# Optimization experiments

Hardware: AMD Instinct MI355X
Metric: run time of the kernel (lower is better)

Reference implementation:

```python
import jax, jax.numpy as jnp
from jax import lax

D_MODEL = 1024
BATCH = 2
SEQ = 8192
DEPTH = 2
DEC_BATCH = 32
DEC_SEQ = 32

A_HEADS = 8
A_HEAD_DIM = 64
DA = A_HEADS * A_HEAD_DIM
W_LORA = 64
A_LORA = 64
V_LORA = 32
G_LORA = 160
RWKV_COLS = 3 * DA + W_LORA + A_LORA + G_LORA
B_HEADS = 4
B_KEY_DIM = 128
B_VAL_DIM = 128
BK = B_HEADS * B_KEY_DIM
DB = B_HEADS * B_VAL_DIM
HGRN_COLS = 2 * BK + 2 * DB
GATE_COLS = 2 * D_MODEL
P_TOTAL = RWKV_COLS + HGRN_COLS + GATE_COLS
D_FF = 4 * D_MODEL
HGRN_BLOCK = 16
RMS_EPS = 1e-6
GN_EPS = 64e-5


def rmsnorm(x, w):
    xf = x.astype(jnp.float32)
    y = xf * lax.rsqrt(jnp.mean(xf * xf, axis=-1, keepdims=True) + RMS_EPS)
    return (y * w.astype(jnp.float32)).astype(x.dtype)


def rwkv7_recurrence(r, w, k, v, a, b, s0):
    f32 = jnp.float32
    xs = tuple(jnp.moveaxis(t.astype(f32), 1, 0) for t in (r, w, k, v, a, b))

    def step(s, inp):
        r_t, w_t, k_t, v_t, a_t, b_t = inp
        sa = jnp.einsum('bhvk,bhk->bhv', s, a_t)
        s = s * w_t[:, :, None, :] + sa[..., None] * b_t[:, :, None, :] + v_t[..., None] * k_t[:, :, None, :]
        return s, jnp.einsum('bhvk,bhk->bhv', s, r_t)

    s, ys = lax.scan(step, s0.astype(f32), xs)
    return jnp.moveaxis(ys, 0, 1), s


def hgrn2_chunked(q, k, v, logf, s0):
    f32 = jnp.float32
    bsz, t_len, n_h, _ = q.shape
    v_dim = v.shape[-1]
    pad = (-t_len) % HGRN_BLOCK

    def prep(t):
        t = jnp.pad(t.astype(f32), ((0, 0), (0, pad), (0, 0), (0, 0)))
        t = t.reshape(bsz, -1, HGRN_BLOCK, n_h, t.shape[-1])
        return jnp.transpose(t, (1, 0, 3, 2, 4))

    mask = jnp.tril(jnp.ones((HGRN_BLOCK, HGRN_BLOCK), dtype=bool))[:, :, None]

    def step(s, inp):
        qc, kc, vc, gc = inp
        g_cum = jnp.cumsum(gc, axis=2)
        diff = g_cum[:, :, :, None, :] - g_cum[:, :, None, :, :]
        decay = jnp.exp(jnp.where(mask, diff, -jnp.inf))
        att = jnp.einsum('bhtk,bhtsk,bhsk->bhts', qc, decay, kc)
        o = jnp.einsum('bhtk,bhkv->bhtv', qc * jnp.exp(g_cum), s) + jnp.einsum('bhts,bhsv->bhtv', att, vc)
        g_last = g_cum[:, :, -1:, :]
        s = jnp.exp(g_last[:, :, 0, :])[..., None] * s + jnp.einsum('bhsk,bhsv->bhkv', kc * jnp.exp(g_last - g_cum), vc)
        return s, o

    s, o = lax.scan(step, s0.astype(f32), (prep(q), prep(k), prep(v), prep(logf)))
    o = jnp.transpose(o, (1, 0, 3, 2, 4)).reshape(bsz, -1, n_h, v_dim)[:, :t_len]
    return o, s


def token_mixer(h, l, lb, shift_prev, s_rwkv, s_hgrn, v_first, p):
    f32 = jnp.float32
    bsz, t_len, _ = h.shape
    proj = h @ p['w_in'][l]
    rw = proj[..., :RWKV_COLS]
    hg = proj[..., RWKV_COLS:RWKV_COLS + HGRN_COLS]
    gates = jax.nn.sigmoid(proj[..., RWKV_COLS + HGRN_COLS:])

    prev = jnp.concatenate([shift_prev[:, None, :].astype(rw.dtype), rw[:, :-1]], axis=1)
    rw_mix = rw + (prev - rw) * p['rwkv_mu'][l]
    r, k, v, wl, al, gl = jnp.split(rw_mix, [DA, 2 * DA, 3 * DA, 3 * DA + W_LORA, 3 * DA + W_LORA + A_LORA], axis=-1)
    w_raw = (p['rwkv_w0'][l] + jnp.tanh(wl) @ p['rwkv_w2'][l]).astype(f32)
    decay = jnp.exp(-jnp.exp(-jax.nn.softplus(-w_raw) - 0.5))
    a = jax.nn.sigmoid((p['rwkv_a0'][l] + al @ p['rwkv_a2'][l]).astype(f32))
    g = jax.nn.sigmoid(gl) @ p['rwkv_g2'][l]
    if l == 0:
        v_first = v
    else:
        vg = jax.nn.sigmoid(p['rwkv_v0'][l - 1] + (v @ p['rwkv_vres_w1'][l - 1]) @ p['rwkv_vres_w2'][l - 1])
        v = v + (v_first - v) * vg

    def heads(t):
        return t.reshape(bsz, t_len, A_HEADS, A_HEAD_DIM).astype(f32)

    r_h, v_h, a_h, w_h = heads(r), heads(v), heads(a), heads(decay)
    kk = heads(k * p['rwkv_k_k'][l])
    kk = kk * lax.rsqrt(jnp.maximum(jnp.sum(kk * kk, axis=-1, keepdims=True), 1e-24))
    k_a = p['rwkv_k_a'][l].astype(f32).reshape(A_HEADS, A_HEAD_DIM)
    k_h = heads(k) * (1.0 + (a_h - 1.0) * k_a)
    y, s_rwkv_new = rwkv7_recurrence(r_h, w_h, k_h, v_h, -kk, kk * a_h, s_rwkv)
    g_mean = jnp.mean(y, axis=-1, keepdims=True)
    g_var = jnp.mean(jnp.square(y - g_mean), axis=-1, keepdims=True)
    y = (y - g_mean) * lax.rsqrt(g_var + GN_EPS) * p['rwkv_ln_w'][l].astype(f32).reshape(A_HEADS, A_HEAD_DIM) \
        + p['rwkv_ln_b'][l].astype(f32).reshape(A_HEADS, A_HEAD_DIM)
    y = y + jnp.sum(r_h * k_h * p['rwkv_r_k'][l].astype(f32), axis=-1, keepdims=True) * v_h
    y_a = (y.reshape(bsz, t_len, DA).astype(h.dtype) * g) @ p['w_out_a'][l]

    q, fz, i_in, og = jnp.split(hg, [BK, 2 * BK, 2 * BK + DB], axis=-1)
    f = lb + (1.0 - lb) * jax.nn.sigmoid(fz.astype(f32))

    def bheads(t, d):
        return t.reshape(bsz, t_len, B_HEADS, d)

    o, s_hgrn_new = hgrn2_chunked(bheads(jax.nn.silu(q), B_KEY_DIM), bheads(1.0 - f, B_KEY_DIM),
                                  bheads(i_in, B_VAL_DIM), bheads(jnp.log(f), B_KEY_DIM), s_hgrn)
    o = o * lax.rsqrt(jnp.mean(o * o, axis=-1, keepdims=True) + RMS_EPS)
    o = o.reshape(bsz, t_len, DB).astype(h.dtype) * p['hgrn_norm_w'][l] * jax.nn.silu(og)
    y_b = o @ p['w_out_b'][l]

    mix = (gates[..., :D_MODEL] * y_a + gates[..., D_MODEL:] * y_b) @ p['w_out'][l]
    return mix, v_first, rw[:, -1], s_rwkv_new.astype(h.dtype), s_hgrn_new.astype(h.dtype)


def trunk(x, state_shift, state_rwkv, state_hgrn, p):
    lb_soft = jax.nn.softmax(p['hgrn_lb_logits'].astype(jnp.float32), axis=0)
    lb_all = jnp.cumsum(lb_soft, axis=0) - lb_soft[0]
    v_first = None
    shifts, rwkv_states, hgrn_states = [], [], []
    for l in range(DEPTH):
        h = rmsnorm(x, p['norm_mix'][l])
        mix, v_first, sh, sa, sb = token_mixer(h, l, lb_all[l], state_shift[l], state_rwkv[l], state_hgrn[l], v_first, p)
        x = x + mix
        h = rmsnorm(x, p['norm_ffn'][l])
        x = x + jnp.square(jax.nn.relu(h @ p['w_ffn_up'][l])) @ p['w_ffn_down'][l]
        shifts.append(sh)
        rwkv_states.append(sa)
        hgrn_states.append(sb)
    y = rmsnorm(x, p['norm_final'])
    return y, jnp.stack(shifts), jnp.stack(rwkv_states), jnp.stack(hgrn_states)


def setup_inputs(seed: int = 0) -> dict:
    key = jax.random.key(seed)
    ks = iter(jax.random.split(key, 40))
    f32 = jnp.float32

    def nrm(shape, scale):
        return jax.random.normal(next(ks), shape, f32) * scale

    def gain(shape):
        return 1.0 + nrm(shape, 0.02)

    return {
        'x_prompt': nrm((BATCH, SEQ, D_MODEL), 1.0),
        'x_sample': nrm((DEC_BATCH, DEC_SEQ, D_MODEL), 1.0),
        'state_shift': nrm((DEPTH, DEC_BATCH, RWKV_COLS), 1.0),
        'state_rwkv': nrm((DEPTH, DEC_BATCH, A_HEADS, A_HEAD_DIM, A_HEAD_DIM), 0.2),
        'state_hgrn': nrm((DEPTH, DEC_BATCH, B_HEADS, B_KEY_DIM, B_VAL_DIM), 0.5),
        'norm_mix': gain((DEPTH, D_MODEL)),
        'w_in': nrm((DEPTH, D_MODEL, P_TOTAL), D_MODEL ** -0.5),
        'rwkv_mu': jax.random.uniform(next(ks), (DEPTH, RWKV_COLS), f32, 0.2, 0.8),
        'rwkv_w0': jax.random.uniform(next(ks), (DEPTH, DA), f32, -6.0, 1.0),
        'rwkv_w2': nrm((DEPTH, W_LORA, DA), 0.1 * W_LORA ** -0.5),
        'rwkv_a0': nrm((DEPTH, DA), 0.1),
        'rwkv_a2': nrm((DEPTH, A_LORA, DA), 0.1 * A_LORA ** -0.5),
        'rwkv_g2': nrm((DEPTH, G_LORA, DA), G_LORA ** -0.5),
        'rwkv_v0': 1.0 + nrm((DEPTH - 1, DA), 0.1),
        'rwkv_vres_w1': nrm((DEPTH - 1, DA, V_LORA), DA ** -0.5),
        'rwkv_vres_w2': nrm((DEPTH - 1, V_LORA, DA), 0.1 * V_LORA ** -0.5),
        'rwkv_k_k': 0.85 + nrm((DEPTH, DA), 0.02),
        'rwkv_k_a': gain((DEPTH, DA)),
        'rwkv_r_k': nrm((DEPTH, A_HEADS, A_HEAD_DIM), 0.1),
        'rwkv_ln_w': gain((DEPTH, DA)),
        'rwkv_ln_b': nrm((DEPTH, DA), 0.02),
        'hgrn_lb_logits': nrm((DEPTH, BK), 0.1),
        'hgrn_norm_w': gain((DEPTH, DB)),
        'w_out_a': nrm((DEPTH, DA, D_MODEL), DA ** -0.5),
        'w_out_b': nrm((DEPTH, DB, D_MODEL), DB ** -0.5),
        'w_out': nrm((DEPTH, D_MODEL, D_MODEL), D_MODEL ** -0.5),
        'norm_ffn': gain((DEPTH, D_MODEL)),
        'w_ffn_up': nrm((DEPTH, D_MODEL, D_FF), D_MODEL ** -0.5),
        'w_ffn_down': nrm((DEPTH, D_FF, D_MODEL), D_FF ** -0.5),
        'norm_final': gain((D_MODEL,)),
    }


def reference(x_prompt, x_sample, state_shift, state_rwkv, state_hgrn, norm_mix, w_in, rwkv_mu, rwkv_w0, rwkv_w2,
              rwkv_a0, rwkv_a2, rwkv_g2, rwkv_v0, rwkv_vres_w1, rwkv_vres_w2, rwkv_k_k, rwkv_k_a, rwkv_r_k,
              rwkv_ln_w, rwkv_ln_b, hgrn_lb_logits, hgrn_norm_w, w_out_a, w_out_b, w_out, norm_ffn, w_ffn_up,
              w_ffn_down, norm_final):
    p = dict(norm_mix=norm_mix, w_in=w_in, rwkv_mu=rwkv_mu, rwkv_w0=rwkv_w0, rwkv_w2=rwkv_w2, rwkv_a0=rwkv_a0,
             rwkv_a2=rwkv_a2, rwkv_g2=rwkv_g2, rwkv_v0=rwkv_v0, rwkv_vres_w1=rwkv_vres_w1,
             rwkv_vres_w2=rwkv_vres_w2, rwkv_k_k=rwkv_k_k, rwkv_k_a=rwkv_k_a, rwkv_r_k=rwkv_r_k,
             rwkv_ln_w=rwkv_ln_w, rwkv_ln_b=rwkv_ln_b, hgrn_lb_logits=hgrn_lb_logits, hgrn_norm_w=hgrn_norm_w,
             w_out_a=w_out_a, w_out_b=w_out_b, w_out=w_out, norm_ffn=norm_ffn, w_ffn_up=w_ffn_up,
             w_ffn_down=w_ffn_down, norm_final=norm_final)
    dt = x_prompt.dtype
    bp = x_prompt.shape[0]
    zero_shift = jnp.zeros((DEPTH, bp, RWKV_COLS), dt)
    zero_rwkv = jnp.zeros((DEPTH, bp, A_HEADS, A_HEAD_DIM, A_HEAD_DIM), dt)
    zero_hgrn = jnp.zeros((DEPTH, bp, B_HEADS, B_KEY_DIM, B_VAL_DIM), dt)
    y_prompt, shift_p, rwkv_p, hgrn_p = trunk(x_prompt, zero_shift, zero_rwkv, zero_hgrn, p)
    y_sample, shift_s, rwkv_s, hgrn_s = trunk(x_sample, state_shift, state_rwkv, state_hgrn, p)
    return (y_prompt, y_sample, shift_p, rwkv_p, hgrn_p, shift_s, rwkv_s, hgrn_s)
```

## Files before the change

kernel.hip:

```cpp
#include <hip/hip_runtime.h>
#include <hip/hip_cooperative_groups.h>
#include <cstdio>
namespace cg = cooperative_groups;
#define VRES 1
namespace pg8 {
#define PG8_LAS __attribute__((address_space(3)))
typedef unsigned short bf16_t;
typedef short bf16x8 __attribute__((ext_vector_type(8)));
typedef float f32x4 __attribute__((ext_vector_type(4)));
typedef unsigned u32x4 __attribute__((ext_vector_type(4)));
constexpr int BM = 256, BK = 64, HALF = 128, HTB = HALF * BK * 2  , STAGE_BYTES = 8 * HTB, NXCD = 8, WGM = 8;

__host__ __device__ __forceinline__ int lds_byte(int r, int c) { const int st = (r >> 4) * 2 + (c >> 5), rr = r & 15, cc = c & 31, ob = rr * 64 + cc * 2; return st * 1024 + (ob ^ (((ob >> 9) & 1) << 5)); }
__host__ __device__ __forceinline__ void stage_rc(int b, int& R, int& C) { const int st = b / 1024, sb = b % 1024, swz = sb ^ (((sb >> 9) & 1) << 5); R = (st >> 1) * 16 + swz / 64; C = (st & 1) * 32 + (swz % 64) / 2; }
__host__ __device__ __forceinline__ int perm32(int rho) { const int n = rho >> 4, i = rho & 15; return 8 * (i >> 2) + 4 * n + (i & 3); }

struct Unit { int pm, pn; };
struct Gemm { const bf16_t* A; const bf16_t* Bt; int M, N, K, ld; };

struct StaticOrder {
    int nM, nN, nwg, G, c;
    __host__ __device__ void init(int M, int N, int G_, int c_) { nM = M / BM; nN = N / BM; nwg = nM * nN; G = G_; c = c_; }
    __host__ __device__ bool next(int i, Unit& u) const {
        const long L = (long)i * G + c; if (L >= nwg) return false;
// ... 254 lines not shown
                    const size_t off = (size_t)row * 1024 + col0 + bj * 128;
                    const u32x4 tv = *(const u32x4*)(Tm + off);
                    u32x4 pv = (u32x4){0u, 0u, 0u, 0u};
                    if (ACC) pv = *(const u32x4*)(M + off);
                    const f32x4 a0 = acc[ai][bj][m][0] * s, a1 = acc[ai][bj][m][1] * s;
                    float o[8];
                    o[0] = sigm(a0[0]) * lo16(tv.x); o[1] = sigm(a0[1]) * hi16(tv.x); o[2] = sigm(a0[2]) * lo16(tv.y); o[3] = sigm(a0[3]) * hi16(tv.y);
                    o[4] = sigm(a1[0]) * lo16(tv.z); o[5] = sigm(a1[1]) * hi16(tv.z); o[6] = sigm(a1[2]) * lo16(tv.w); o[7] = sigm(a1[3]) * hi16(tv.w);
                    if (ACC) { o[0] += lo16(pv.x); o[1] += hi16(pv.x); o[2] += lo16(pv.y); o[3] += hi16(pv.y); o[4] += lo16(pv.z); o[5] += hi16(pv.z); o[6] += lo16(pv.w); o[7] += hi16(pv.w); }
                    u32x4 w; w.x = cvt_pk_bf16(o[0], o[1]); w.y = cvt_pk_bf16(o[2], o[3]); w.z = cvt_pk_bf16(o[4], o[5]); w.w = cvt_pk_bf16(o[6], o[7]);
                    *(u32x4*)(M + off) = w; } }
    }
};
struct EpiResid {
    static constexpr bool PERM = false, AFTER_DRAIN = false;
    float* X; bf16_t* XB; float* rowss_out; const float* Xp0; const float* Xs0;
    __device__ __forceinline__ void operator()(const f32x4 (&acc)[2][2][4][2], const pg8::Unit& u, int wr, int wc, int fr, int fq) const {
        const int row0 = u.pm * 256 + wr * 64 + fr, col0 = u.pn * 256 + wc * 32 + 4 * fq;
#pragma unroll
        for (int ai = 0; ai < 2; ++ai)
#pragma unroll
            for (int m = 0; m < 4; ++m) {
                const int row = row0 + ai * 128 + m * 16;
                float* xp = X + (size_t)row * 1024 + col0; bf16_t* bp = XB + (size_t)row * 1024 + col0;
                const float* xi = Xp0 ? (row < T_P ? Xp0 + (size_t)row * 1024 + col0 : Xs0 + (size_t)(row - T_P) * 1024 + col0) : xp;
                float ss = 0.f;
#pragma unroll
                for (int bj = 0; bj < 2; ++bj)
#pragma unroll
                    for (int n = 0; n < 2; ++n) {
                        f32x4 xv = *(const f32x4*)(xi + bj * 128 + n * 16) + acc[ai][bj][m][n];
                        *(f32x4*)(xp + bj * 128 + n * 16) = xv;
                        ss += (xv[0] * xv[0] + xv[1] * xv[1]) + (xv[2] * xv[2] + xv[3] * xv[3]);
                        u32x2 w; w.x = cvt_pk_bf16(xv[0], xv[1]); w.y = cvt_pk_bf16(xv[2], xv[3]);
                        *(u32x2*)(bp + bj * 128 + n * 16) = w; }
                ss += __shfl_xor(ss, 16); ss += __shfl_xor(ss, 32);
                if (fq == 0) atomicAdd(rowss_out + row, ss); }
    }
};
template <class Epi> __device__ __forceinline__ void run_gemm(LAS unsigned char* lds, const bf16_t* A, const bf16_t* Bt, int N, int K, const Epi& E) {
    pg8::StaticOrder S; S.init(T_ALL, N, (int)gridDim.x, bidx());
    pg8::Gemm g; g.A = A; g.Bt = Bt; g.M = T_ALL; g.N = N; g.K = K; g.ld = K;
    pg8::gemm_phase<Epi, pg8::StaticOrder, false>(lds, g, S, E, nullptr);
}


// ... 9 lines not shown
#pragma unroll
        for (int ai = 0; ai < 2; ++ai)
#pragma unroll
            for (int m = 0; m < 4; ++m) { float* xp = PART + (size_t)(row0 + ai * 128 + m * 16) * 1024 + col0;
#pragma unroll
                for (int bj = 0; bj < 2; ++bj)
#pragma unroll
                    for (int n = 0; n < 2; ++n) *(f32x4*)(xp + bj * 128 + n * 16) = acc[ai][bj][m][n]; }
    }
};
constexpr size_t OFF_PART = OFF_B + 4 * SLOT;
__device__ __forceinline__ void run_ffn_down(LAS unsigned char* lds, const bf16_t* HID, const bf16_t* WDN, const EpiResid& E, float* PART) {
    { pg8::StaticOrder S; S.init(T_P, 1024, (int)gridDim.x, bidx());
      pg8::Gemm g; g.A = HID; g.Bt = WDN; g.M = T_P; g.N = 1024; g.K = 4096; g.ld = 4096;
      pg8::gemm_phase<EpiResid, pg8::StaticOrder, false>(lds, g, S, E, nullptr); }
    { const int t = bidx(); OneUnit S; S.valid = t < 64; const int sl = t & 3, u = (t >> 2) & 15; S.pm = 64 + (u >> 2); S.pn = u & 3;
      pg8::Gemm g; g.A = HID + sl * 1024; g.Bt = WDN + sl * 1024; g.M = T_ALL; g.N = 1024; g.K = 1024; g.ld = 4096;
      EpiPartial EA; EA.PART = PART + (size_t)sl * 1024 * 1024;
      pg8::gemm_phase<EpiPartial, OneUnit, false>(lds, g, S, EA, nullptr); }
}
__device__ void finalize_sample(const Ctx& p, float* rowss_out) {
    unsigned char* ws = uptr(p.ws); bf16_t* XB = (bf16_t*)(ws + OFF_XB); const float* PART = (const float*)(ws + OFF_PART);
    const int tid = tidx(); const int wave = __builtin_amdgcn_readfirstlane(tid >> 6), lane = tid & 63;
    for (int row = T_P + bidx() * 8 + wave; row < T_ALL; row += gridDim.x * 8) {
        float* src = p.out + (size_t)row * 1024; const float* pr = PART + (size_t)(row - T_P) * 1024; float ss = 0.f;
#pragma unroll
        for (int i = 0; i < 4; ++i) { const int c = i * 256 + lane * 4; float4 v = *(const float4*)(src + c);
#pragma unroll
            for (int sl = 0; sl < 4; ++sl) { const float4 q = *(const float4*)(pr + (size_t)sl * 1024 * 1024 + c); v.x += q.x; v.y += q.y; v.z += q.z; v.w += q.w; }
            *(float4*)(src + c) = v;
            ss += v.x * v.x + v.y * v.y + v.z * v.z + v.w * v.w; u32x2 w; w.x = cvt_pk_bf16(v.x, v.y); w.y = cvt_pk_bf16(v.z, v.w); *(u32x2*)(XB + (size_t)row * 1024 + c) = w; }
        ss = wsum(ss); if (lane == 0) rowss_out[row] = ss;
    }
}
__device__ void conv_T(const float* __restrict__ src, int ld, int s0, int cnt, int K, const float* __restrict__ scale, bf16_t* __restrict__ dst, int d0, LAS unsigned char* lds) {
    LAS float* ts = (LAS float*)lds;
    const int tid = tidx(); const int nkt = K / 256, ntile = (cnt / 32) * nkt;
    for (int tile = bidx(); tile < ntile; tile += gridDim.x) {
        const int n0 = (tile / nkt) * 32, k0 = (tile % nkt) * 256;
        { const int kk = tid >> 3, nq = tid & 7; float4 v[4]; float sc[4];
#pragma unroll
          for (int r = 0; r < 4; ++r) { v[r] = *(const float4*)(src + (size_t)(k0 + r * 64 + kk) * ld + s0 + n0 + nq * 4); sc[r] = scale ? scale[k0 + r * 64 + kk] : 1.0f; }
#pragma unroll
          for (int r = 0; r < 4; ++r) { LAS float* q = ts + (nq * 4) * 257 + r * 64 + kk; q[0] = v[r].x * sc[r]; q[257] = v[r].y * sc[r]; q[514] = v[r].z * sc[r]; q[771] = v[r].w * sc[r]; } }
// ... 31 lines not shown
    conv_T(win, 5920, 4896, 1024, 1024, nm, (bf16_t*)(ws + OFF_WGB), 0, lds);
    conv_T(INP(p, 23) + (size_t)l * 512 * 1024, 1024, 0, 1024, 512, nullptr, (bf16_t*)(ws + OFF_WOA), 0, lds);
    conv_T(INP(p, 24) + (size_t)l * 512 * 1024, 1024, 0, 1024, 512, nullptr, (bf16_t*)(ws + OFF_WOB), 0, lds);
    conv_T(INP(p, 25) + (size_t)l * 1024 * 1024, 1024, 0, 1024, 1024, nullptr, (bf16_t*)(ws + OFF_WO), 0, lds);
    conv_T(INP(p, 27) + (size_t)l * 1024 * 4096, 4096, 0, 4096, 1024, INP(p, 26) + l * 1024, (bf16_t*)(ws + OFF_WUP), 0, lds);
    conv_T(INP(p, 28) + (size_t)l * 4096 * 1024, 1024, 0, 1024, 4096, nullptr, (bf16_t*)(ws + OFF_WDN), 0, lds);
}
__device__ void phase_x0(const Ctx& p) {
    const int tid = tidx(); const int wave = __builtin_amdgcn_readfirstlane(tid >> 6), lane = tid & 63;
    unsigned char* ws = uptr(p.ws);
    float* rowss = (float*)(ws + OFF_SM + SM_ROWSS); bf16_t* XB = (bf16_t*)(ws + OFF_XB);
    for (int row = bidx() * 8 + wave; row < T_ALL; row += gridDim.x * 8) {
        const float* src = row < T_P ? INP(p, 0) + (size_t)row * 1024 : INP(p, 1) + (size_t)(row - T_P) * 1024;
        float ss = 0.f;
#pragma unroll
        for (int i = 0; i < 4; ++i) { const int c = i * 256 + lane * 4; const float4 v = *(const float4*)(src + c);
            ss += v.x * v.x + v.y * v.y + v.z * v.z + v.w * v.w; u32x2 w; w.x = cvt_pk_bf16(v.x, v.y); w.y = cvt_pk_bf16(v.z, v.w); *(u32x2*)(XB + (size_t)row * 1024 + c) = w; }
        ss = wsum(ss); if (lane == 0) rowss[row] = ss;
    }
    for (int i = bidx() * 512 + tidx(); i < 4 * T_ALL; i += gridDim.x * 512) rowss[T_ALL + i] = 0.f;
}
__device__ __forceinline__ u32x2 pack4(float a, float b, float c, float d) { u32x2 w; w.x = cvt_pk_bf16(a, b); w.y = cvt_pk_bf16(c, d); return w; }
__device__ void phase_prep(const Ctx& p, int l, LAS unsigned char* lds) {
    constexpr int MXS = 1832, MIDS = 40;
    unsigned char* ws = uptr(p.ws);
    const bf16_t* PR = (const bf16_t*)(ws + OFF_A);
    LAS bf16_t* MX = (LAS bf16_t*)lds; LAS bf16_t* MID = (LAS bf16_t*)(lds + 32 * MXS * 2);
    const int tid = tidx(); const int wave = __builtin_amdgcn_readfirstlane(tid >> 6), lane = tid & 63, fr = lane & 15, fq = lane >> 4;
    const float* mu = INP(p, 7) + l * 1824;
    const bf16_t* w2T = (const bf16_t*)(ws + OFF_SM + SM_W2T); const bf16_t* a2T = (const bf16_t*)(ws + OFF_SM + SM_A2T); const bf16_t* g2T = (const bf16_t*)(ws + OFF_SM + SM_G2T);
    const bf16_t* v1T = (const bf16_t*)(ws + OFF_SM + SM_V1T); const bf16_t* v2T = (const bf16_t*)(ws + OFF_SM + SM_V2T);
// ... 304 lines not shown
                for (int e = 0; e < 4; ++e) { y[vt][e] -= mean; sq += y[vt][e] * y[vt][e]; }
            sq += __shfl_xor(sq, 16); sq += __shfl_xor(sq, 32);
            const float rs = rsqrtf(sq * (1.0f / 64.0f) + 64e-5f);
#pragma unroll
            for (int vt = 0; vt < 4; ++vt) {
                const float vv[4] = {lo16(vw[vt].x), hi16(vw[vt].x), lo16(vw[vt].y), hi16(vw[vt].y)}, g4[4] = {lo16(gg[vt].x), hi16(gg[vt].x), lo16(gg[vt].y), hi16(gg[vt].y)};
                float o[4];
#pragma unroll
                for (int e = 0; e < 4; ++e) o[e] = (y[vt][e] * rs * gw[vt][e] + gb[vt][e] + bn * vv[e]) * g4[e];
                *(u32x2*)(YA + ob + vt * 16 + 4 * fq) = pack4(o[0], o[1], o[2], o[3]);
            }
        }
    }
}
__device__ __forceinline__ float lb_of(const Ctx& p, int l, int c) { if (l == 0) return 0.f; const float* z = INP(p, 21); const float z0 = z[c], z1 = z[512 + c]; return __builtin_amdgcn_rcpf(1.0f + __expf(z0 - z1)); }
__device__ __forceinline__ void hgrn_scan(const bf16_t* __restrict__ PH, int t0, int nsteps, int h, int half, int kh, int lane, float lb, f2 (&S)[32], float& cp, bf16_t* __restrict__ OHp, float* __restrict__ ckp, LAS float* L) {
    const bf16_t* row = PH + (size_t)t0 * 2048 + h * 128 + kh * 64 + lane; const int voff = 1024 + (half - kh) * 64;
    unsigned short q1[3], q2[3], q3[3];
    { const bf16_t* r = row; q1[0] = r[0]; q1[1] = r[512]; q1[2] = r[voff];
      r = row + 2048; q2[0] = r[0]; q2[1] = r[512]; q2[2] = r[voff];
      r = row + 4096; q3[0] = r[0]; q3[1] = r[512]; q3[2] = r[voff]; }
    const LAS f32x4* pf = (const LAS f32x4*)L;
#pragma unroll 1
    for (int s = 0; s < nsteps; ++s) {
        const float ql = bf2f(q1[0]), fz = bf2f(q1[1]), v = bf2f(q1[2]);
#pragma unroll
        for (int j = 0; j < 3; ++j) { q1[j] = q2[j]; q2[j] = q3[j]; }
        { const bf16_t* r = row + (size_t)(s + 3 < nsteps ? s + 3 : nsteps - 1) * 2048; q3[0] = r[0]; q3[1] = r[512]; q3[2] = r[voff]; }
        const float fl = lb + (1.0f - lb) * sigm(fz);
        cp *= fl;
        if (ckp && (s & 31) == 31 && s < 127) ckp[(s >> 5) * 128 + lane] = cp;
        L[lane] = fl; L[64 + lane] = ql * sigm(ql);
        f32x4 F[2][4], Q[2][4];
#pragma unroll
        for (int i = 0; i < 4; ++i) { F[0][i] = pf[i]; Q[0][i] = pf[16 + i]; }
        const f2 v2 = {v, v}; f2 o2 = {0.f, 0.f}, o3 = {0.f, 0.f};
#pragma unroll
        for (int g = 0; g < 4; ++g) {
            if (g < 3) {
#pragma unroll
                for (int i = 0; i < 4; ++i) { F[(g + 1) & 1][i] = pf[(g + 1) * 4 + i]; Q[(g + 1) & 1][i] = pf[16 + (g + 1) * 4 + i]; } }
            __builtin_amdgcn_sched_barrier(0);
#pragma unroll
            for (int i = 0; i < 4; ++i) {
                const f32x4 f4 = F[g & 1][i], q4 = Q[g & 1][i]; const int idx = (g * 4 + i) * 2;
                const f2 f01 = {f4[0], f4[1]}, f23 = {f4[2], f4[3]}, q01 = {q4[0], q4[1]}, q23 = {q4[2], q4[3]};
                S[idx] = pfma(f01, S[idx] - v2, v2); o2 = pfma(S[idx], q01, o2);
                S[idx + 1] = pfma(f23, S[idx + 1] - v2, v2); o3 = pfma(S[idx + 1], q23, o3);
            }
        }
        OHp[(size_t)(t0 + s) * 512 + h * 128 + half * 64 + lane] = f2bf((o2[0] + o2[1]) + (o3[0] + o3[1]));
    }
}
constexpr size_t OFF_PGC = OFF_B + 3 * SLOT + 32 * MiB;
__device__ void phase_hgrn_scan(const Ctx& p, int l, LAS unsigned char* lds) {
    unsigned char* ws = uptr(p.ws);
    const bf16_t* PH = (const bf16_t*)(ws + OFF_A); bf16_t* OH0 = (bf16_t*)(ws + OFF_B + 2 * SLOT); bf16_t* OH1 = (bf16_t*)(ws + OFF_B + 5 * SLOT);
    float* UCH = (float*)(ws + OFF_B + 3 * SLOT); float* PGH = (float*)(ws + OFF_SM + SM_PGH); float* PGC = (float*)(ws + OFF_PGC);
    const int tid = tidx(); const int wave = __builtin_amdgcn_readfirstlane(tid >> 6), lane = tid & 63;
    LAS float* L = (LAS float*)(lds + wave * 1024);
    for (int item = bidx() * 8 + wave; item < 2048; item += gridDim.x * 8) {
        const int kh = item & 1, half = (item >> 1) & 1, h = (item >> 2) & 3, c = (item >> 4) & 63, b = item >> 10, idx = item >> 2;
        f2 S[32];
#pragma unroll
        for (int k = 0; k < 32; ++k) S[k] = (f2){0.f, 0.f};
        float cp = 1.f;
        hgrn_scan(PH, b * 8192 + c * 128, 128, h, half, kh, lane, lb_of(p, l, h * 128 + kh * 64 + lane), S, cp, kh ? OH1 : OH0, half == 0 ? PGC + (size_t)idx * 384 + kh * 64 : nullptr, L);
        float* up = UCH + (size_t)idx * 16384 + (size_t)(kh * 64) * 128 + half * 64 + lane;
#pragma unroll
        for (int k = 0; k < 32; ++k) { up[(2 * k) * 128] = S[k][0]; up[(2 * k + 1) * 128] = S[k][1]; }
        if (half == 0) PGH[idx * 128 + kh * 64 + lane] = cp;
    }
    if (wave < 2) {
        for (int item = bidx() * 2 + wave; item < 512; item += gridDim.x * 2) {
            const int kh = item & 1, half = (item >> 1) & 1, h = (item >> 2) & 3, s = item >> 4;
            const size_t so = (((size_t)l * 32 + s) * 4 + h) * 16384 + (size_t)(kh * 64) * 128 + half * 64 + lane;
            f2 S[32];
            const float* stp = INP(p, 4) + so;
#pragma unroll
            for (int k = 0; k < 32; ++k) S[k] = (f2){stp[(2 * k) * 128], stp[(2 * k + 1) * 128]};
            float cp = 1.f;
            hgrn_scan(PH, T_P + s * 32, 32, h, half, kh, lane, lb_of(p, l, h * 128 + kh * 64 + lane), S, cp, kh ? OH1 : OH0, nullptr, L);
#pragma unroll
            for (int k = 0; k < 32; ++k) { p.out[O_HGS + so + (2 * k) * 128] = S[k][0]; p.out[O_HGS + so + (2 * k + 1) * 128] = S[k][1]; }
        }
    }
}
__device__ void phase_hgrn_chain(const Ctx& p, int l) {
    unsigned char* ws = uptr(p.ws);
    float* UCH = (float*)(ws + OFF_B + 3 * SLOT); const float* PGH = (const float*)(ws + OFF_SM + SM_PGH);
    for (int gid = bidx() * 512 + tidx(); gid < 131072; gid += gridDim.x * 512) {
        const int b = gid >> 16, h = (gid >> 14) & 3, k = (gid >> 7) & 127, v = gid & 127;
        float s = 0.f;
        for (int c0 = 0; c0 < 64; c0 += 8) {
            float u[8], pg[8];
#pragma unroll
            for (int j = 0; j < 8; ++j) { const size_t idx = (size_t)(b * 64 + c0 + j) * 4 + h; u[j] = UCH[idx * 16384 + k * 128 + v]; pg[j] = PGH[idx * 128 + k]; }
#pragma unroll
            for (int j = 0; j < 8; ++j) { const size_t idx = (size_t)(b * 64 + c0 + j) * 4 + h; UCH[idx * 16384 + k * 128 + v] = s; s = fmaf(pg[j], s, u[j]); }
        }
        p.out[O_HGP + (((size_t)l * 2 + b) * 4 + h) * 16384 + k * 128 + v] = s;
    }
}
__device__ void phase_hgrn_fix(const Ctx& p, int l, LAS unsigned char* lds) {
    unsigned char* ws = uptr(p.ws);
    const bf16_t* PH = (const bf16_t*)(ws + OFF_A); const bf16_t* OH = (const bf16_t*)(ws + OFF_B + 2 * SLOT); const float* UCH = (const float*)(ws + OFF_B + 3 * SLOT);
    const float* PGC = (const float*)(ws + OFF_PGC); const bf16_t* OH1 = (const bf16_t*)(ws + OFF_B + 5 * SLOT);
    bf16_t* YB = (bf16_t*)(ws + OFF_B + SLOT);
    const int tid = tidx(); const int wave = __builtin_amdgcn_readfirstlane(tid >> 6), lane = tid & 63, fr = lane & 15, fq = lane >> 4;
    const float* nw = INP(p, 22) + l * 512;
    constexpr int QS = 136;
    LAS bf16_t* QT = (LAS bf16_t*)(lds + wave * 16384);
    for (int item = bidx() * 8 + wave; item < 2048; item += gridDim.x * 8) {
        const int tq = item & 3, idx = item >> 2, h = idx & 3, c = (idx >> 2) & 63, b = idx >> 8;
        const float lbl = lb_of(p, l, h * 128 + lane), lbh = lb_of(p, l, h * 128 + 64 + lane);
        const int tbase = b * 8192 + c * 128 + tq * 32;
        float rl = 1.f, rh = 1.f;
        if (tq) { rl = PGC[(size_t)idx * 384 + (tq - 1) * 128 + lane]; rh = PGC[(size_t)idx * 384 + (tq - 1) * 128 + 64 + lane]; }
        const bf16_t* row = PH + (size_t)tbase * 2048 + h * 128 + lane;
#pragma unroll 1
        for (int t8 = 0; t8 < 32; t8 += 8) {
            unsigned short rq[8][4];
// ... 11 lines not shown
#pragma unroll
        for (int vt = 0; vt < 8; ++vt) {
            acc[vt][0] = (f32x4){0.f, 0.f, 0.f, 0.f}; acc[vt][1] = (f32x4){0.f, 0.f, 0.f, 0.f};
#pragma unroll
            for (int ks = 0; ks < 4; ++ks) {
                const float* sp = sb + (size_t)(ks * 32 + fq * 8) * 128 + vt * 16;
                u32x4 w; w.x = cvt_pk_bf16(sp[0], sp[128]); w.y = cvt_pk_bf16(sp[256], sp[384]); w.z = cvt_pk_bf16(sp[512], sp[640]); w.w = cvt_pk_bf16(sp[768], sp[896]);
                const bf16x8 X = __builtin_bit_cast(bf16x8, w);
                acc[vt][0] = __builtin_amdgcn_mfma_f32_16x16x32_bf16(X, *(const LAS bf16x8*)(QT + fr * QS + ks * 32 + fq * 8), acc[vt][0], 0, 0, 0);
                acc[vt][1] = __builtin_amdgcn_mfma_f32_16x16x32_bf16(X, *(const LAS bf16x8*)(QT + (16 + fr) * QS + ks * 32 + fq * 8), acc[vt][1], 0, 0, 0);
            }
        }
#pragma unroll
        for (int tt = 0; tt < 2; ++tt) {
            const int t = tbase + tt * 16 + fr;
            const bf16_t* op = OH + (size_t)t * 512 + h * 128 + 4 * fq; const bf16_t* op1 = OH1 + (size_t)t * 512 + h * 128 + 4 * fq; const bf16_t* gp = PH + (size_t)t * 2048 + 1536 + h * 128 + 4 * fq;
            float o[8][4]; float ss = 0.f;
#pragma unroll
            for (int vt = 0; vt < 8; ++vt) { const u32x2 ow = *(const u32x2*)(op + vt * 16), ox = *(const u32x2*)(op1 + vt * 16);
                o[vt][0] = acc[vt][tt][0] + (lo16(ow.x) + lo16(ox.x)); o[vt][1] = acc[vt][tt][1] + (hi16(ow.x) + hi16(ox.x)); o[vt][2] = acc[vt][tt][2] + (lo16(ow.y) + lo16(ox.y)); o[vt][3] = acc[vt][tt][3] + (hi16(ow.y) + hi16(ox.y));
                ss += (o[vt][0] * o[vt][0] + o[vt][1] * o[vt][1]) + (o[vt][2] * o[vt][2] + o[vt][3] * o[vt][3]); }
            ss += __shfl_xor(ss, 16); ss += __shfl_xor(ss, 32);
            const float rs = rsqrtf(ss * (1.0f / 128.0f) + 1e-6f);
#pragma unroll
            for (int vt = 0; vt < 8; ++vt) { const u32x2 gw = *(const u32x2*)(gp + vt * 16); const float4 n4 = *(const float4*)(nw + h * 128 + vt * 16 + 4 * fq);
                const float g4[4] = {lo16(gw.x), hi16(gw.x), lo16(gw.y), hi16(gw.y)}, nn[4] = {n4.x, n4.y, n4.z, n4.w}; float r[4];
#pragma unroll
                for (int e = 0; e < 4; ++e) r[e] = o[vt][e] * rs * nn[e] * g4[e] * sigm(g4[e]);
                *(u32x2*)(YB + (size_t)t * 512 + h * 128 + vt * 16 + 4 * fq) = pack4(r[0], r[1], r[2], r[3]); }
        }
    }
    if (wave == 0) {
        for (int item = bidx(); item < 128; item += gridDim.x) {
            const int s = item >> 2, h = item & 3;
            const float nw0 = nw[h * 128 + lane], nw1 = nw[h * 128 + 64 + lane];
#pragma unroll 4
            for (int tt = 0; tt < 32; ++tt) {
                const int t = T_P + s * 32 + tt;
                const float o0 = bf2f(OH[(size_t)t * 512 + h * 128 + lane]) + bf2f(OH1[(size_t)t * 512 + h * 128 + lane]), o1 = bf2f(OH[(size_t)t * 512 + h * 128 + 64 + lane]) + bf2f(OH1[(size_t)t * 512 + h * 128 + 64 + lane]);
                const float g0 = bf2f(PH[(size_t)t * 2048 + 1536 + h * 128 + lane]), g1 = bf2f(PH[(size_t)t * 2048 + 1536 + h * 128 + 64 + lane]);
                const float rs = rsqrtf(wsum_fast(o0 * o0 + o1 * o1) * (1.0f / 128.0f) + 1e-6f);
                YB[(size_t)t * 512 + h * 128 + lane] = f2bf(o0 * rs * nw0 * g0 * sigm(g0));
                YB[(size_t)t * 512 + h * 128 + 64 + lane] = f2bf(o1 * rs * nw1 * g1 * sigm(g1));
            }
        }
    }
}
__device__ void phase_final(const Ctx& p) {
    const int tid = tidx(); const int wave = __builtin_amdgcn_readfirstlane(tid >> 6), lane = tid & 63;
    const float* nf = INP(p, 29); const float* PART = (const float*)(uptr(p.ws) + OFF_PART);
    for (int row = bidx() * 8 + wave; row < T_ALL; row += gridDim.x * 8) {
        float* xp = p.out + (size_t)row * 1024; float4 v[4]; float ss = 0.f;
#pragma unroll
        for (int i = 0; i < 4; ++i) { v[i] = *(const float4*)(xp + i * 256 + lane * 4);
            if (row >= T_P) { const float* pr = PART + (size_t)(row - T_P) * 1024 + i * 256 + lane * 4;
#pragma unroll
                for (int sl = 0; sl < 4; ++sl) { const float4 q = *(const float4*)(pr + (size_t)sl * 1024 * 1024); v[i].x += q.x; v[i].y += q.y; v[i].z += q.z; v[i].w += q.w; } }
            ss += v[i].x * v[i].x + v[i].y * v[i].y + v[i].z * v[i].z + v[i].w * v[i].w; }
        const float s = rsqrtf(wsum(ss) * (1.0f / 1024.0f) + 1e-6f);
#pragma unroll
        for (int i = 0; i < 4; ++i) { const int c = i * 256 + lane * 4; const float4 w = *(const float4*)(nf + c);
            v[i].x *= s * w.x; v[i].y *= s * w.y; v[i].z *= s * w.z; v[i].w *= s * w.w; *(float4*)(xp + c) = v[i]; }
    }
}
#define VRES 1
#define GEMM_PRO unsigned char* ws = uptr(p.ws); float* rowss = (float*)(ws + OFF_SM + SM_ROWSS); bf16_t* XB = (bf16_t*)(ws + OFF_XB); \
    const float* rs_mix = rowss + (size_t)(2 * l) * T_ALL; float* rs_ffn = rowss + (size_t)(2 * l + 1) * T_ALL; float* rs_next = rowss + (size_t)(2 * l + 2) * T_ALL; (void)rs_mix; (void)rs_ffn; (void)rs_next; (void)XB
__global__ void __launch_bounds__(512, 2) mega_fwd(Params prm) {
    extern __shared__ __attribute__((aligned(16))) unsigned char lds_raw[];
    LAS unsigned char* lds = (LAS unsigned char*)lds_raw;
    cg::grid_group grid = cg::this_grid();
    Ctx p; p.ws = prm.ws; p.out = prm.out;
// ... 20 lines not shown
        case 2: phase_prep(p, l, lds); break;
        case 3: phase_rwkv_scan(p, l, lds); break;
        case 4: phase_rwkv_chain(p, l); break;
        case 5: phase_rwkv_fix(p, l); break;
        case 6: { GEMM_PRO; EpiBf<0> E; E.O = (bf16_t*)(ws + OFF_A); E.ldc = 2048; E.rowss = rs_mix; run_gemm(lds, XB, (const bf16_t*)(ws + OFF_WHG), 2048, 1024, E); } break;
        case 7: phase_hgrn_scan(p, l, lds); break;
        case 8: phase_hgrn_chain(p, l); phase_convert_late(p, l, lds); break;
        case 9: phase_hgrn_fix(p, l, lds); break;
        case 10: {
            GEMM_PRO; bf16_t* TA = (bf16_t*)(ws + OFF_A); bf16_t* TB = (bf16_t*)(ws + OFF_A + 34 * MiB);
            { EpiBf<2> E; E.O = TA; E.ldc = 1024; E.rowss = nullptr; run_gemm(lds, (const bf16_t*)(ws + OFF_B), (const bf16_t*)(ws + OFF_WOA), 1024, 512, E); }
            { EpiGate<0> E; E.M = TA; E.Tm = TA; E.rowss = rs_mix; run_gemm(lds, XB, (const bf16_t*)(ws + OFF_WGA), 1024, 1024, E); }
            { EpiBf<2> E; E.O = TB; E.ldc = 1024; E.rowss = nullptr; run_gemm(lds, (const bf16_t*)(ws + OFF_B + SLOT), (const bf16_t*)(ws + OFF_WOB), 1024, 512, E); }
            { EpiGate<1> E; E.M = TA; E.Tm = TB; E.rowss = rs_mix; run_gemm(lds, XB, (const bf16_t*)(ws + OFF_WGB), 1024, 1024, E); }
        } break;
        case 11: { GEMM_PRO; EpiResid E; E.X = p.out; E.XB = XB; E.rowss_out = rs_ffn; E.Xp0 = l == 0 ? INP(p, 0) : nullptr; E.Xs0 = l == 0 ? INP(p, 1) : nullptr; run_gemm(lds, (const bf16_t*)(ws + OFF_A), (const bf16_t*)(ws + OFF_WO), 1024, 1024, E); } break;
        case 12: { GEMM_PRO; EpiBf<1> E; E.O = (bf16_t*)(ws + OFF_A); E.ldc = 4096; E.rowss = rs_ffn; run_gemm(lds, XB, (const bf16_t*)(ws + OFF_WUP), 4096, 1024, E); } break;
        default: { GEMM_PRO; EpiResid E; E.X = p.out; E.XB = XB; E.rowss_out = rs_next; E.Xp0 = nullptr; E.Xs0 = nullptr; run_ffn_down(lds, (const bf16_t*)(ws + OFF_A), (const bf16_t*)(ws + OFF_WDN), E, (float*)(ws + OFF_PART)); } break;
        }
        xcd_barrier(xb);
    }
    phase_final(p);
}

extern "C" void kernel_launch(void* const* d_in, const int* in_sizes, int n_in, void* d_out, int out_size, void* d_ws, size_t ws_size, hipStream_t stream) {
    constexpr int LDS_BYTES = 131072 + 64;
    static int grid_blocks = 0;
    if (grid_blocks == 0) {
        int dev = 0, cus = 0, per_cu = 0;
        hipGetDevice(&dev);
        hipDeviceGetAttribute(&cus, hipDeviceAttributeMultiprocessorCount, dev);
        hipFuncSetAttribute((const void*)mega_fwd, hipFuncAttributeMaxDynamicSharedMemorySize, LDS_BYTES);
        hipOccupancyMaxActiveBlocksPerMultiprocessor(&per_cu, (const void*)mega_fwd, 512, LDS_BYTES);
// ... 13 lines not shown
```

Baseline: 3.082 ms.

## Rework HGRN scan to full-key waves, widen FFN-down split-K, copy input early

The HGRN2 chunk scan now gives each wave both 64-key halves of a head (64 f2 state registers) instead of splitting keys across two waves. This removes the second output buffer and its extra reads and adds in the fix phase, but it halves the number of scanning waves and doubles register pressure per wave. The sample-row FFN-down split-K goes from 4 to 8 slices over 128 blocks, which spreads that small GEMM wider at the cost of summing more partial buffers. The layer-0 residual input is also copied into the output during the early conversion pass, which removes the conditional input pointer from the residual epilogue.

```diff
diff --git a/kernel.hip b/kernel.hip
--- a/kernel.hip
+++ b/kernel.hip
@@ -292,7 +292,7 @@
 };
 struct EpiResid {
     static constexpr bool PERM = false, AFTER_DRAIN = false;
-    float* X; bf16_t* XB; float* rowss_out; const float* Xp0; const float* Xs0;
+    float* X; bf16_t* XB; float* rowss_out;
     __device__ __forceinline__ void operator()(const f32x4 (&acc)[2][2][4][2], const pg8::Unit& u, int wr, int wc, int fr, int fq) const {
         const int row0 = u.pm * 256 + wr * 64 + fr, col0 = u.pn * 256 + wc * 32 + 4 * fq;
 #pragma unroll
@@ -301,13 +301,12 @@
             for (int m = 0; m < 4; ++m) {
                 const int row = row0 + ai * 128 + m * 16;
                 float* xp = X + (size_t)row * 1024 + col0; bf16_t* bp = XB + (size_t)row * 1024 + col0;
-                const float* xi = Xp0 ? (row < T_P ? Xp0 + (size_t)row * 1024 + col0 : Xs0 + (size_t)(row - T_P) * 1024 + col0) : xp;
                 float ss = 0.f;
 #pragma unroll
                 for (int bj = 0; bj < 2; ++bj)
 #pragma unroll
                     for (int n = 0; n < 2; ++n) {
-                        f32x4 xv = *(const f32x4*)(xi + bj * 128 + n * 16) + acc[ai][bj][m][n];
+                        f32x4 xv = *(const f32x4*)(xp + bj * 128 + n * 16) + acc[ai][bj][m][n];
                         *(f32x4*)(xp + bj * 128 + n * 16) = xv;
                         ss += (xv[0] * xv[0] + xv[1] * xv[1]) + (xv[2] * xv[2] + xv[3] * xv[3]);
                         u32x2 w; w.x = cvt_pk_bf16(xv[0], xv[1]); w.y = cvt_pk_bf16(xv[2], xv[3]);
@@ -347,8 +346,8 @@
     { pg8::StaticOrder S; S.init(T_P, 1024, (int)gridDim.x, bidx());
       pg8::Gemm g; g.A = HID; g.Bt = WDN; g.M = T_P; g.N = 1024; g.K = 4096; g.ld = 4096;
       pg8::gemm_phase<EpiResid, pg8::StaticOrder, false>(lds, g, S, E, nullptr); }
-    { const int t = bidx(); OneUnit S; S.valid = t < 64; const int sl = t & 3, u = (t >> 2) & 15; S.pm = 64 + (u >> 2); S.pn = u & 3;
-      pg8::Gemm g; g.A = HID + sl * 1024; g.Bt = WDN + sl * 1024; g.M = T_ALL; g.N = 1024; g.K = 1024; g.ld = 4096;
+    { const int t = bidx(); OneUnit S; S.valid = t < 128; const int sl = t & 7, u = (t >> 3) & 15; S.pm = 64 + (u >> 2); S.pn = u & 3;
+      pg8::Gemm g; g.A = HID + sl * 512; g.Bt = WDN + sl * 512; g.M = T_ALL; g.N = 1024; g.K = 512; g.ld = 4096;
       EpiPartial EA; EA.PART = PART + (size_t)sl * 1024 * 1024;
       pg8::gemm_phase<EpiPartial, OneUnit, false>(lds, g, S, EA, nullptr); }
 }
@@ -360,7 +359,7 @@
 #pragma unroll
         for (int i = 0; i < 4; ++i) { const int c = i * 256 + lane * 4; float4 v = *(const float4*)(src + c);
 #pragma unroll
-            for (int sl = 0; sl < 4; ++sl) { const float4 q = *(const float4*)(pr + (size_t)sl * 1024 * 1024 + c); v.x += q.x; v.y += q.y; v.z += q.z; v.w += q.w; }
+            for (int sl = 0; sl < 8; ++sl) { const float4 q = *(const float4*)(pr + (size_t)sl * 1024 * 1024 + c); v.x += q.x; v.y += q.y; v.z += q.z; v.w += q.w; }
             *(float4*)(src + c) = v;
             ss += v.x * v.x + v.y * v.y + v.z * v.z + v.w * v.w; u32x2 w; w.x = cvt_pk_bf16(v.x, v.y); w.y = cvt_pk_bf16(v.z, v.w); *(u32x2*)(XB + (size_t)row * 1024 + c) = w; }
         ss = wsum(ss); if (lane == 0) rowss_out[row] = ss;
@@ -422,7 +421,7 @@
         const float* src = row < T_P ? INP(p, 0) + (size_t)row * 1024 : INP(p, 1) + (size_t)(row - T_P) * 1024;
         float ss = 0.f;
 #pragma unroll
-        for (int i = 0; i < 4; ++i) { const int c = i * 256 + lane * 4; const float4 v = *(const float4*)(src + c);
+        for (int i = 0; i < 4; ++i) { const int c = i * 256 + lane * 4; const float4 v = *(const float4*)(src + c); *(float4*)(p.out + (size_t)row * 1024 + c) = v;
             ss += v.x * v.x + v.y * v.y + v.z * v.z + v.w * v.w; u32x2 w; w.x = cvt_pk_bf16(v.x, v.y); w.y = cvt_pk_bf16(v.z, v.w); *(u32x2*)(XB + (size_t)row * 1024 + c) = w; }
         ss = wsum(ss); if (lane == 0) rowss[row] = ss;
     }
@@ -757,32 +756,32 @@
     }
 }
 __device__ __forceinline__ float lb_of(const Ctx& p, int l, int c) { if (l == 0) return 0.f; const float* z = INP(p, 21); const float z0 = z[c], z1 = z[512 + c]; return __builtin_amdgcn_rcpf(1.0f + __expf(z0 - z1)); }
-__device__ __forceinline__ void hgrn_scan(const bf16_t* __restrict__ PH, int t0, int nsteps, int h, int half, int kh, int lane, float lb, f2 (&S)[32], float& cp, bf16_t* __restrict__ OHp, float* __restrict__ ckp, LAS float* L) {
-    const bf16_t* row = PH + (size_t)t0 * 2048 + h * 128 + kh * 64 + lane; const int voff = 1024 + (half - kh) * 64;
-    unsigned short q1[3], q2[3], q3[3];
-    { const bf16_t* r = row; q1[0] = r[0]; q1[1] = r[512]; q1[2] = r[voff];
-      r = row + 2048; q2[0] = r[0]; q2[1] = r[512]; q2[2] = r[voff];
-      r = row + 4096; q3[0] = r[0]; q3[1] = r[512]; q3[2] = r[voff]; }
+__device__ __forceinline__ void hgrn_scan(const bf16_t* __restrict__ PH, int t0, int nsteps, int h, int half, int lane, float lbl, float lbh, f2 (&S)[64], float& cpl, float& cph, bf16_t* __restrict__ OH, float* __restrict__ ckp, LAS float* L) {
+    const bf16_t* row = PH + (size_t)t0 * 2048 + h * 128 + lane;
+    unsigned short q1[5], q2[5], q3[5];
+    { const bf16_t* r = row; q1[0] = r[0]; q1[1] = r[64]; q1[2] = r[512]; q1[3] = r[576]; q1[4] = r[1024 + half * 64];
+      r = row + 2048; q2[0] = r[0]; q2[1] = r[64]; q2[2] = r[512]; q2[3] = r[576]; q2[4] = r[1024 + half * 64];
+      r = row + 4096; q3[0] = r[0]; q3[1] = r[64]; q3[2] = r[512]; q3[3] = r[576]; q3[4] = r[1024 + half * 64]; }
     const LAS f32x4* pf = (const LAS f32x4*)L;
 #pragma unroll 1
     for (int s = 0; s < nsteps; ++s) {
-        const float ql = bf2f(q1[0]), fz = bf2f(q1[1]), v = bf2f(q1[2]);
-#pragma unroll
-        for (int j = 0; j < 3; ++j) { q1[j] = q2[j]; q2[j] = q3[j]; }
-        { const bf16_t* r = row + (size_t)(s + 3 < nsteps ? s + 3 : nsteps - 1) * 2048; q3[0] = r[0]; q3[1] = r[512]; q3[2] = r[voff]; }
-        const float fl = lb + (1.0f - lb) * sigm(fz);
-        cp *= fl;
-        if (ckp && (s & 31) == 31 && s < 127) ckp[(s >> 5) * 128 + lane] = cp;
-        L[lane] = fl; L[64 + lane] = ql * sigm(ql);
+        const float ql = bf2f(q1[0]), qh = bf2f(q1[1]), fzl = bf2f(q1[2]), fzh = bf2f(q1[3]), v = bf2f(q1[4]);
+#pragma unroll
+        for (int j = 0; j < 5; ++j) { q1[j] = q2[j]; q2[j] = q3[j]; }
+        { const bf16_t* r = row + (size_t)(s + 3 < nsteps ? s + 3 : nsteps - 1) * 2048; q3[0] = r[0]; q3[1] = r[64]; q3[2] = r[512]; q3[3] = r[576]; q3[4] = r[1024 + half * 64]; }
+        const float fl = lbl + (1.0f - lbl) * sigm(fzl), fh = lbh + (1.0f - lbh) * sigm(fzh);
+        cpl *= fl; cph *= fh;
+        if (ckp && (s & 31) == 31 && s < 127) { ckp[(s >> 5) * 128 + lane] = cpl; ckp[(s >> 5) * 128 + 64 + lane] = cph; }
+        L[lane] = fl; L[64 + lane] = fh; L[128 + lane] = ql * sigm(ql); L[192 + lane] = qh * sigm(qh);
         f32x4 F[2][4], Q[2][4];
 #pragma unroll
-        for (int i = 0; i < 4; ++i) { F[0][i] = pf[i]; Q[0][i] = pf[16 + i]; }
+        for (int i = 0; i < 4; ++i) { F[0][i] = pf[i]; Q[0][i] = pf[32 + i]; }
         const f2 v2 = {v, v}; f2 o2 = {0.f, 0.f}, o3 = {0.f, 0.f};
 #pragma unroll
-        for (int g = 0; g < 4; ++g) {
-            if (g < 3) {
-#pragma unroll
-                for (int i = 0; i < 4; ++i) { F[(g + 1) & 1][i] = pf[(g + 1) * 4 + i]; Q[(g + 1) & 1][i] = pf[16 + (g + 1) * 4 + i]; } }
+        for (int g = 0; g < 8; ++g) {
+            if (g < 7) {
+#pragma unroll
+                for (int i = 0; i < 4; ++i) { F[(g + 1) & 1][i] = pf[(g + 1) * 4 + i]; Q[(g + 1) & 1][i] = pf[32 + (g + 1) * 4 + i]; } }
             __builtin_amdgcn_sched_barrier(0);
 #pragma unroll
             for (int i = 0; i < 4; ++i) {
@@ -792,40 +791,40 @@
                 S[idx + 1] = pfma(f23, S[idx + 1] - v2, v2); o3 = pfma(S[idx + 1], q23, o3);
             }
         }
-        OHp[(size_t)(t0 + s) * 512 + h * 128 + half * 64 + lane] = f2bf((o2[0] + o2[1]) + (o3[0] + o3[1]));
-    }
-}
-constexpr size_t OFF_PGC = OFF_B + 3 * SLOT + 32 * MiB;
+        OH[(size_t)(t0 + s) * 512 + h * 128 + half * 64 + lane] = f2bf((o2[0] + o2[1]) + (o3[0] + o3[1]));
+    }
+}
 __device__ void phase_hgrn_scan(const Ctx& p, int l, LAS unsigned char* lds) {
     unsigned char* ws = uptr(p.ws);
-    const bf16_t* PH = (const bf16_t*)(ws + OFF_A); bf16_t* OH0 = (bf16_t*)(ws + OFF_B + 2 * SLOT); bf16_t* OH1 = (bf16_t*)(ws + OFF_B + 5 * SLOT);
-    float* UCH = (float*)(ws + OFF_B + 3 * SLOT); float* PGH = (float*)(ws + OFF_SM + SM_PGH); float* PGC = (float*)(ws + OFF_PGC);
+    const bf16_t* PH = (const bf16_t*)(ws + OFF_A); bf16_t* OH = (bf16_t*)(ws + OFF_B + 2 * SLOT); float* UCH = (float*)(ws + OFF_B + 3 * SLOT); float* PGH = (float*)(ws + OFF_SM + SM_PGH);
+    float* PGC = (float*)(ws + OFF_B + 5 * SLOT);
     const int tid = tidx(); const int wave = __builtin_amdgcn_readfirstlane(tid >> 6), lane = tid & 63;
-    LAS float* L = (LAS float*)(lds + wave * 1024);
-    for (int item = bidx() * 8 + wave; item < 2048; item += gridDim.x * 8) {
-        const int kh = item & 1, half = (item >> 1) & 1, h = (item >> 2) & 3, c = (item >> 4) & 63, b = item >> 10, idx = item >> 2;
-        f2 S[32];
-#pragma unroll
-        for (int k = 0; k < 32; ++k) S[k] = (f2){0.f, 0.f};
-        float cp = 1.f;
-        hgrn_scan(PH, b * 8192 + c * 128, 128, h, half, kh, lane, lb_of(p, l, h * 128 + kh * 64 + lane), S, cp, kh ? OH1 : OH0, half == 0 ? PGC + (size_t)idx * 384 + kh * 64 : nullptr, L);
-        float* up = UCH + (size_t)idx * 16384 + (size_t)(kh * 64) * 128 + half * 64 + lane;
-#pragma unroll
-        for (int k = 0; k < 32; ++k) { up[(2 * k) * 128] = S[k][0]; up[(2 * k + 1) * 128] = S[k][1]; }
-        if (half == 0) PGH[idx * 128 + kh * 64 + lane] = cp;
-    }
-    if (wave < 2) {
-        for (int item = bidx() * 2 + wave; item < 512; item += gridDim.x * 2) {
-            const int kh = item & 1, half = (item >> 1) & 1, h = (item >> 2) & 3, s = item >> 4;
-            const size_t so = (((size_t)l * 32 + s) * 4 + h) * 16384 + (size_t)(kh * 64) * 128 + half * 64 + lane;
-            f2 S[32];
+    LAS float* L = (LAS float*)(lds + wave * 4096);
+    if (wave < 4) {
+        for (int item = bidx() * 4 + wave; item < 1024; item += gridDim.x * 4) {
+            const int half = item & 1, h = (item >> 1) & 3, c = (item >> 3) & 63, b = item >> 9, idx = item >> 1;
+            f2 S[64];
+#pragma unroll
+            for (int k = 0; k < 64; ++k) S[k] = (f2){0.f, 0.f};
+            float cpl = 1.f, cph = 1.f;
+            hgrn_scan(PH, b * 8192 + c * 128, 128, h, half, lane, lb_of(p, l, h * 128 + lane), lb_of(p, l, h * 128 + 64 + lane), S, cpl, cph, OH, half == 0 ? PGC + (size_t)idx * 384 : nullptr, L);
+            float* up = UCH + (size_t)idx * 16384 + half * 64 + lane;
+#pragma unroll
+            for (int k = 0; k < 64; ++k) { up[(2 * k) * 128] = S[k][0]; up[(2 * k + 1) * 128] = S[k][1]; }
+            if (half == 0) { PGH[idx * 128 + lane] = cpl; PGH[idx * 128 + 64 + lane] = cph; }
+        }
+    } else if (wave == 4) {
+        for (int item = bidx(); item < 256; item += gridDim.x) {
+            const int half = item & 1, h = (item >> 1) & 3, s = item >> 3;
+            const size_t so = (((size_t)l * 32 + s) * 4 + h) * 16384 + half * 64 + lane;
+            f2 S[64];
             const float* stp = INP(p, 4) + so;
 #pragma unroll
-            for (int k = 0; k < 32; ++k) S[k] = (f2){stp[(2 * k) * 128], stp[(2 * k + 1) * 128]};
-            float cp = 1.f;
-            hgrn_scan(PH, T_P + s * 32, 32, h, half, kh, lane, lb_of(p, l, h * 128 + kh * 64 + lane), S, cp, kh ? OH1 : OH0, nullptr, L);
-#pragma unroll
-            for (int k = 0; k < 32; ++k) { p.out[O_HGS + so + (2 * k) * 128] = S[k][0]; p.out[O_HGS + so + (2 * k + 1) * 128] = S[k][1]; }
+            for (int k = 0; k < 64; ++k) S[k] = (f2){stp[(2 * k) * 128], stp[(2 * k + 1) * 128]};
+            float cpl = 1.f, cph = 1.f;
+            hgrn_scan(PH, T_P + s * 32, 32, h, half, lane, lb_of(p, l, h * 128 + lane), lb_of(p, l, h * 128 + 64 + lane), S, cpl, cph, OH, nullptr, L);
+#pragma unroll
+            for (int k = 0; k < 64; ++k) { p.out[O_HGS + so + (2 * k) * 128] = S[k][0]; p.out[O_HGS + so + (2 * k + 1) * 128] = S[k][1]; }
         }
     }
 }
@@ -848,7 +847,7 @@
 __device__ void phase_hgrn_fix(const Ctx& p, int l, LAS unsigned char* lds) {
     unsigned char* ws = uptr(p.ws);
     const bf16_t* PH = (const bf16_t*)(ws + OFF_A); const bf16_t* OH = (const bf16_t*)(ws + OFF_B + 2 * SLOT); const float* UCH = (const float*)(ws + OFF_B + 3 * SLOT);
-    const float* PGC = (const float*)(ws + OFF_PGC); const bf16_t* OH1 = (const bf16_t*)(ws + OFF_B + 5 * SLOT);
+    const float* PGC = (const float*)(ws + OFF_B + 5 * SLOT);
     bf16_t* YB = (bf16_t*)(ws + OFF_B + SLOT);
     const int tid = tidx(); const int wave = __builtin_amdgcn_readfirstlane(tid >> 6), lane = tid & 63, fr = lane & 15, fq = lane >> 4;
     const float* nw = INP(p, 22) + l * 512;
@@ -890,11 +889,11 @@
 #pragma unroll
         for (int tt = 0; tt < 2; ++tt) {
             const int t = tbase + tt * 16 + fr;
-            const bf16_t* op = OH + (size_t)t * 512 + h * 128 + 4 * fq; const bf16_t* op1 = OH1 + (size_t)t * 512 + h * 128 + 4 * fq; const bf16_t* gp = PH + (size_t)t * 2048 + 1536 + h * 128 + 4 * fq;
+            const bf16_t* op = OH + (size_t)t * 512 + h * 128 + 4 * fq; const bf16_t* gp = PH + (size_t)t * 2048 + 1536 + h * 128 + 4 * fq;
             float o[8][4]; float ss = 0.f;
 #pragma unroll
-            for (int vt = 0; vt < 8; ++vt) { const u32x2 ow = *(const u32x2*)(op + vt * 16), ox = *(const u32x2*)(op1 + vt * 16);
-                o[vt][0] = acc[vt][tt][0] + (lo16(ow.x) + lo16(ox.x)); o[vt][1] = acc[vt][tt][1] + (hi16(ow.x) + hi16(ox.x)); o[vt][2] = acc[vt][tt][2] + (lo16(ow.y) + lo16(ox.y)); o[vt][3] = acc[vt][tt][3] + (hi16(ow.y) + hi16(ox.y));
+            for (int vt = 0; vt < 8; ++vt) { const u32x2 ow = *(const u32x2*)(op + vt * 16);
+                o[vt][0] = acc[vt][tt][0] + lo16(ow.x); o[vt][1] = acc[vt][tt][1] + hi16(ow.x); o[vt][2] = acc[vt][tt][2] + lo16(ow.y); o[vt][3] = acc[vt][tt][3] + hi16(ow.y);
                 ss += (o[vt][0] * o[vt][0] + o[vt][1] * o[vt][1]) + (o[vt][2] * o[vt][2] + o[vt][3] * o[vt][3]); }
             ss += __shfl_xor(ss, 16); ss += __shfl_xor(ss, 32);
             const float rs = rsqrtf(ss * (1.0f / 128.0f) + 1e-6f);
@@ -913,7 +912,7 @@
 #pragma unroll 4
             for (int tt = 0; tt < 32; ++tt) {
                 const int t = T_P + s * 32 + tt;
-                const float o0 = bf2f(OH[(size_t)t * 512 + h * 128 + lane]) + bf2f(OH1[(size_t)t * 512 + h * 128 + lane]), o1 = bf2f(OH[(size_t)t * 512 + h * 128 + 64 + lane]) + bf2f(OH1[(size_t)t * 512 + h * 128 + 64 + lane]);
+                const float o0 = bf2f(OH[(size_t)t * 512 + h * 128 + lane]), o1 = bf2f(OH[(size_t)t * 512 + h * 128 + 64 + lane]);
                 const float g0 = bf2f(PH[(size_t)t * 2048 + 1536 + h * 128 + lane]), g1 = bf2f(PH[(size_t)t * 2048 + 1536 + h * 128 + 64 + lane]);
                 const float rs = rsqrtf(wsum_fast(o0 * o0 + o1 * o1) * (1.0f / 128.0f) + 1e-6f);
                 YB[(size_t)t * 512 + h * 128 + lane] = f2bf(o0 * rs * nw0 * g0 * sigm(g0));
@@ -931,7 +930,7 @@
         for (int i = 0; i < 4; ++i) { v[i] = *(const float4*)(xp + i * 256 + lane * 4);
             if (row >= T_P) { const float* pr = PART + (size_t)(row - T_P) * 1024 + i * 256 + lane * 4;
 #pragma unroll
-                for (int sl = 0; sl < 4; ++sl) { const float4 q = *(const float4*)(pr + (size_t)sl * 1024 * 1024); v[i].x += q.x; v[i].y += q.y; v[i].z += q.z; v[i].w += q.w; } }
+                for (int sl = 0; sl < 8; ++sl) { const float4 q = *(const float4*)(pr + (size_t)sl * 1024 * 1024); v[i].x += q.x; v[i].y += q.y; v[i].z += q.z; v[i].w += q.w; } }
             ss += v[i].x * v[i].x + v[i].y * v[i].y + v[i].z * v[i].z + v[i].w * v[i].w; }
         const float s = rsqrtf(wsum(ss) * (1.0f / 1024.0f) + 1e-6f);
 #pragma unroll
@@ -982,9 +981,9 @@
             { EpiBf<2> E; E.O = TB; E.ldc = 1024; E.rowss = nullptr; run_gemm(lds, (const bf16_t*)(ws + OFF_B + SLOT), (const bf16_t*)(ws + OFF_WOB), 1024, 512, E); }
             { EpiGate<1> E; E.M = TA; E.Tm = TB; E.rowss = rs_mix; run_gemm(lds, XB, (const bf16_t*)(ws + OFF_WGB), 1024, 1024, E); }
         } break;
-        case 11: { GEMM_PRO; EpiResid E; E.X = p.out; E.XB = XB; E.rowss_out = rs_ffn; E.Xp0 = l == 0 ? INP(p, 0) : nullptr; E.Xs0 = l == 0 ? INP(p, 1) : nullptr; run_gemm(lds, (const bf16_t*)(ws + OFF_A), (const bf16_t*)(ws + OFF_WO), 1024, 1024, E); } break;
+        case 11: { GEMM_PRO; EpiResid E; E.X = p.out; E.XB = XB; E.rowss_out = rs_ffn; run_gemm(lds, (const bf16_t*)(ws + OFF_A), (const bf16_t*)(ws + OFF_WO), 1024, 1024, E); } break;
         case 12: { GEMM_PRO; EpiBf<1> E; E.O = (bf16_t*)(ws + OFF_A); E.ldc = 4096; E.rowss = rs_ffn; run_gemm(lds, XB, (const bf16_t*)(ws + OFF_WUP), 4096, 1024, E); } break;
-        default: { GEMM_PRO; EpiResid E; E.X = p.out; E.XB = XB; E.rowss_out = rs_next; E.Xp0 = nullptr; E.Xs0 = nullptr; run_ffn_down(lds, (const bf16_t*)(ws + OFF_A), (const bf16_t*)(ws + OFF_WDN), E, (float*)(ws + OFF_PART)); } break;
+        default: { GEMM_PRO; EpiResid E; E.X = p.out; E.XB = XB; E.rowss_out = rs_next; run_ffn_down(lds, (const bf16_t*)(ws + OFF_A), (const bf16_t*)(ws + OFF_WDN), E, (float*)(ws + OFF_PART)); } break;
         }
         xcd_barrier(xb);
     }
```

Result: no change. 3.082 ms (-0.0%).
